# Optimization experiments

Measured on AMD Instinct MI355X. Metric: run time of the kernel, lower is better.

Reference implementation:

```python
import jax, jax.numpy as jnp
from jax import lax

D_MODEL = 1024
BATCH = 32
SEQ = 2048
DEPTH = 2
DEC_BATCH = 8
DEC_SEQ = 32
PAST_LEN = 2048

CHUNK = 64
N_MIXERS = 2
N_LAYERS_A = (DEPTH + 1) // 2
N_LAYERS_B = DEPTH // 2
EPS = 1e-6
NEG_INF = -1e30

A_HEADS = 16
A_HEAD_DIM = D_MODEL // A_HEADS
A_BAND_CHUNKS = 8
A_WINDOW = A_BAND_CHUNKS * CHUNK
REL_CLIP = 128

B_HEADS = 16
B_NOPE = 64
B_ROPE = 32
B_VDIM = 64
KV_LORA = 256
Q_LORA = 384
B_IN = Q_LORA + KV_LORA + B_ROPE + B_HEADS * B_VDIM
ROPE_THETA = 10000.0
Q_BLOCK = 128


def rms_norm(x, g):
    xf = x.astype(jnp.float32)
    y = xf * lax.rsqrt(jnp.mean(xf * xf, axis=-1, keepdims=True) + EPS)
    return (y * g.astype(jnp.float32)).astype(x.dtype)


def ada_norm(x, c, g, w_ada, b_ada):
    mod = jax.nn.silu(c) @ w_ada + b_ada
    shift, scale, gate = jnp.split(mod[:, None, :], 3, axis=-1)
    return rms_norm(x, g) * (1 + scale) + shift, gate


def rotary(x, pos):
    half = x.shape[-1] // 2
    inv = ROPE_THETA ** (-jnp.arange(half, dtype=jnp.float32) / half)
    ang = pos.astype(jnp.float32)[:, None] * inv[None, :]
    cos = jnp.cos(ang)[:, None, :]
    sin = jnp.sin(ang)[:, None, :]
    xf = x.astype(jnp.float32)
    x1, x2 = xf[..., :half], xf[..., half:]
    return jnp.concatenate([x1 * cos - x2 * sin, x2 * cos + x1 * sin], -1).astype(x.dtype)


def chunk_mask(qpos, kpos, n_prev):
    qc = (qpos // CHUNK)[:, None]
    kc = (kpos // CHUNK)[None, :]
    m = (kc <= qc) & (kpos[None, :] >= 0)
    if n_prev is not None:
        m = m & (kc >= qc - n_prev)
    return m


def rel_bias(table, qpos, kpos):
    rel = jnp.clip(qpos[:, None] - kpos[None, :], -REL_CLIP, REL_CLIP) + REL_CLIP
    return table[:, rel].astype(jnp.float32)


def attend(q, k, v, bias, mask, scale):
    s = jnp.einsum('bqhd,bkhd->bhqk', q, k).astype(jnp.float32) * scale
    if bias is not None:
        s = s + bias[None]
    s = jnp.where(mask[None, None], s, NEG_INF)
    p = jax.nn.softmax(s, axis=-1).astype(v.dtype)
    return jnp.einsum('bhqk,bkhd->bqhd', p, v)


def a_project(h, w_in, g_q, g_k):
    B, L, _ = h.shape
    q, k, v, z = jnp.split(h @ w_in, 4, axis=-1)
    q = rms_norm(q.reshape(B, L, A_HEADS, A_HEAD_DIM), g_q)
    k = rms_norm(k.reshape(B, L, A_HEADS, A_HEAD_DIM), g_k)
    v = v.reshape(B, L, A_HEADS, A_HEAD_DIM)
    return q, k, v, z


def a_prompt(h, w_in, g_q, g_k, table, w_out):
    B, S, _ = h.shape
    q, k, v, z = a_project(h, w_in, g_q, g_k)
    n_chunks = S // CHUNK
    pad = A_WINDOW
    band = A_WINDOW + CHUNK
    kp = jnp.pad(k, ((0, 0), (pad, 0), (0, 0), (0, 0)))
    vp = jnp.pad(v, ((0, 0), (pad, 0), (0, 0), (0, 0)))
    qc = q.reshape(B, n_chunks, CHUNK, A_HEADS, A_HEAD_DIM).transpose(1, 0, 2, 3, 4)
    q_off = jnp.arange(CHUNK, dtype=jnp.int32)
    k_off = jnp.arange(band, dtype=jnp.int32)
    scale = A_HEAD_DIM ** -0.5

    def one_chunk(args):
        ci, qi = args
        start = ci * CHUNK
        kb = lax.dynamic_slice_in_dim(kp, start, band, axis=1)
        vb = lax.dynamic_slice_in_dim(vp, start, band, axis=1)
        qpos = start + q_off
        kpos = start - pad + k_off
        return attend(qi, kb, vb, rel_bias(table, qpos, kpos),
                      chunk_mask(qpos, kpos, A_BAND_CHUNKS), scale)

    o = lax.map(one_chunk, (jnp.arange(n_chunks, dtype=jnp.int32), qc))
    o = o.transpose(1, 0, 2, 3, 4).reshape(B, S, A_HEADS * A_HEAD_DIM)
    y = (o * jax.nn.silu(z)) @ w_out
    rows = min(A_WINDOW, S)
    return y, k[:, S - rows:], v[:, S - rows:]


def a_sample(h, cache_k, cache_v, w_in, g_q, g_k, table, w_out):
    B, T, _ = h.shape
    q, k, v, z = a_project(h, w_in, g_q, g_k)
    n_cache = cache_k.shape[1]
    kk = jnp.concatenate([cache_k, k], axis=1)
    vv = jnp.concatenate([cache_v, v], axis=1)
    qpos = PAST_LEN + jnp.arange(T, dtype=jnp.int32)
    kpos = jnp.concatenate([PAST_LEN - n_cache + jnp.arange(n_cache, dtype=jnp.int32), qpos])
    o = attend(q, kk, vv, rel_bias(table, qpos, kpos),
               chunk_mask(qpos, kpos, A_BAND_CHUNKS), A_HEAD_DIM ** -0.5)
    y = (o.reshape(B, T, A_HEADS * A_HEAD_DIM) * jax.nn.silu(z)) @ w_out
    return y, k, v


def mla_inputs(h, pos, w_in, g_cq, w_uq, g_ckv, g_qn, g_qr, g_kr):
    B, L, _ = h.shape
    c_q, c_kv, k_r, z = jnp.split(h @ w_in, [Q_LORA, Q_LORA + KV_LORA, Q_LORA + KV_LORA + B_ROPE], axis=-1)
    q = (rms_norm(c_q, g_cq) @ w_uq).reshape(B, L, B_HEADS, B_NOPE + B_ROPE)
    q = jnp.concatenate([rms_norm(q[..., :B_NOPE], g_qn),
                         rotary(rms_norm(q[..., B_NOPE:], g_qr), pos)], axis=-1)
    c_kv = rms_norm(c_kv, g_ckv)
    k_r = rotary(rms_norm(k_r, g_kr)[:, :, None, :], pos)[:, :, 0, :]
    return q, c_kv, k_r, z


def mla_keys(c_kv, k_r, w_ukv, g_kn):
    B, L, _ = c_kv.shape
    kv = (c_kv @ w_ukv).reshape(B, L, B_HEADS, B_NOPE + B_VDIM)
    k = jnp.concatenate([rms_norm(kv[..., :B_NOPE], g_kn),
                         jnp.broadcast_to(k_r[:, :, None, :], (B, L, B_HEADS, B_ROPE))], axis=-1)
    return k, kv[..., B_NOPE:]


def b_prompt(h, w_in, g_cq, w_uq, g_ckv, w_ukv, g_qn, g_qr, g_kn, g_kr, w_out):
    B, S, _ = h.shape
    pos = jnp.arange(S, dtype=jnp.int32)
    q, c_kv, k_r, z = mla_inputs(h, pos, w_in, g_cq, w_uq, g_ckv, g_qn, g_qr, g_kr)
    k, v = mla_keys(c_kv, k_r, w_ukv, g_kn)
    n_blocks = S // Q_BLOCK
    qb = q.reshape(B, n_blocks, Q_BLOCK, B_HEADS, B_NOPE + B_ROPE).transpose(1, 0, 2, 3, 4)
    q_off = jnp.arange(Q_BLOCK, dtype=jnp.int32)
    scale = (B_NOPE + B_ROPE) ** -0.5

    def one_block(args):
        bi, qi = args
        qpos = bi * Q_BLOCK + q_off
        return attend(qi, k, v, None, chunk_mask(qpos, pos, None), scale)

    o = lax.map(one_block, (jnp.arange(n_blocks, dtype=jnp.int32), qb))
    o = o.transpose(1, 0, 2, 3, 4).reshape(B, S, B_HEADS * B_VDIM)
    y = (o * jax.nn.silu(z)) @ w_out
    return y, c_kv, k_r


def b_sample(h, cache_ckv, cache_kr, w_in, g_cq, w_uq, g_ckv, w_ukv, g_qn, g_qr, g_kn, g_kr, w_out):
    B, T, _ = h.shape
    qpos = PAST_LEN + jnp.arange(T, dtype=jnp.int32)
    q, c_kv, k_r, z = mla_inputs(h, qpos, w_in, g_cq, w_uq, g_ckv, g_qn, g_qr, g_kr)
    k, v = mla_keys(jnp.concatenate([cache_ckv, c_kv], axis=1),
                    jnp.concatenate([cache_kr, k_r], axis=1), w_ukv, g_kn)
    kpos = jnp.arange(PAST_LEN + T, dtype=jnp.int32)
    o = attend(q, k, v, None, chunk_mask(qpos, kpos, None), (B_NOPE + B_ROPE) ** -0.5)
    y = (o.reshape(B, T, B_HEADS * B_VDIM) * jax.nn.silu(z)) @ w_out
    return y, c_kv, k_r


def setup_inputs(seed: int = 0) -> dict:
    key = jax.random.key(seed)
    ks = jax.random.split(key, 32)
    f32 = jnp.float32

    def nrm(k, shape, s):
        return jax.random.normal(k, shape, f32) * s

    def gain(k, shape):
        return 1.0 + 0.02 * jax.random.normal(k, shape, f32)

    a_cache = min(A_WINDOW, PAST_LEN)
    D = D_MODEL
    return {
        "x_prompt": nrm(ks[0], (BATCH, SEQ, D), 1.0),
        "x_sample": nrm(ks[1], (DEC_BATCH, DEC_SEQ, D), 1.0),
        "cache_a_k": nrm(ks[2], (N_LAYERS_A, DEC_BATCH, a_cache, A_HEADS, A_HEAD_DIM), 1.0),
        "cache_a_v": nrm(ks[3], (N_LAYERS_A, DEC_BATCH, a_cache, A_HEADS, A_HEAD_DIM), 1.0),
        "cache_mla_ckv": nrm(ks[4], (N_LAYERS_B, DEC_BATCH, PAST_LEN, KV_LORA), 1.0),
        "cache_mla_krope": nrm(ks[5], (N_LAYERS_B, DEC_BATCH, PAST_LEN, B_ROPE), 1.0),
        "c_prompt": nrm(ks[6], (BATCH, D), 1.0),
        "c_sample": nrm(ks[7], (DEC_BATCH, D), 1.0),
        "norm_g": gain(ks[8], (DEPTH, D)),
        "ada_w": nrm(ks[9], (DEPTH, D, 3 * D), 0.5 * D ** -0.5),
        "ada_b": nrm(ks[10], (DEPTH, 3 * D), 0.02),
        "a_w_in": nrm(ks[11], (N_LAYERS_A, D, 4 * D), D ** -0.5),
        "a_g_q": gain(ks[12], (N_LAYERS_A, A_HEAD_DIM)),
        "a_g_k": gain(ks[13], (N_LAYERS_A, A_HEAD_DIM)),
        "a_rel_bias": nrm(ks[14], (N_LAYERS_A, A_HEADS, 2 * REL_CLIP + 1), 0.5),
        "a_w_out": nrm(ks[15], (N_LAYERS_A, D, D), D ** -0.5),
        "b_w_in": nrm(ks[16], (N_LAYERS_B, D, B_IN), D ** -0.5),
        "b_g_cq": gain(ks[17], (N_LAYERS_B, Q_LORA)),
        "b_w_uq": nrm(ks[18], (N_LAYERS_B, Q_LORA, B_HEADS * (B_NOPE + B_ROPE)), Q_LORA ** -0.5),
        "b_g_ckv": gain(ks[19], (N_LAYERS_B, KV_LORA)),
        "b_w_ukv": nrm(ks[20], (N_LAYERS_B, KV_LORA, B_HEADS * (B_NOPE + B_VDIM)), KV_LORA ** -0.5),
        "b_g_qn": gain(ks[21], (N_LAYERS_B, B_NOPE)),
        "b_g_qr": gain(ks[22], (N_LAYERS_B, B_ROPE)),
        "b_g_kn": gain(ks[23], (N_LAYERS_B, B_NOPE)),
        "b_g_kr": gain(ks[24], (N_LAYERS_B, B_ROPE)),
        "b_w_out": nrm(ks[25], (N_LAYERS_B, B_HEADS * B_VDIM, D), (B_HEADS * B_VDIM) ** -0.5),
    }


def reference(x_prompt, x_sample, cache_a_k, cache_a_v, cache_mla_ckv, cache_mla_krope,
              c_prompt, c_sample, norm_g, ada_w, ada_b,
# ... rest of the reference not shown
```

## Files before the change

kernel.hip:

```cpp
#include <hip/hip_runtime.h>
#include <hip/hip_cooperative_groups.h>
#include <cstdio>
#include <cstdint>
namespace cg = cooperative_groups;
#ifndef MULTI_LAUNCH
#define MULTI_LAUNCH 0
#endif
constexpr int DMODEL = 1024, NBP = 32, SEQ = 2048, NBS = 8, TS = 32;
constexpr int MP = NBP * SEQ;
constexpr int M1 = MP + NBS * TS;
constexpr int SA_STRIDE = 576;
constexpr int RA = MP + NBS * SA_STRIDE;
constexpr int SB_STRIDE = 2112;
constexpr int R2 = MP + NBS * SB_STRIDE;
constexpr float EPSN = 1e-6f;
constexpr float LOG2E = 1.4426950408889634f;
constexpr float QSCALE_A = 0.125f * LOG2E;
constexpr float QSCALE_B = 0.10206207261596575f * LOG2E;
namespace pg8 {
#define PG8_LAS __attribute__((address_space(3)))
typedef unsigned short bf16_t;
typedef short bf16x8 __attribute__((ext_vector_type(8)));
typedef float f32x4 __attribute__((ext_vector_type(4)));
typedef unsigned u32x4 __attribute__((ext_vector_type(4)));
// ... 123 lines not shown
        cur = nxt; cA = nA; cB = nB; ++ui;
        if constexpr (ALIGN_EPI) { if (wr == 1) PG8_BAR; }
    }
    PG8_WAIT_V(0);
    if constexpr (!ALIGN_EPI) { if (wr == 0) PG8_BAR; }
    PG8_BAR;
    if constexpr (Epi::AFTER_DRAIN) { E.fused(acc, cur, wr, wc, fr, fq, lds, wid, lane); S.done(cur); }
#undef PG8_SA
#undef PG8_SB
#undef PG8_STAGE
#undef PG8_LDA
#undef PG8_LDB
#undef PG8_MMA
#undef PG8_WAIT_V
#undef PG8_WAIT_L
#undef PG8_BAR
#undef PG8_SCHED
}
typedef unsigned u32x2 __attribute__((ext_vector_type(2)));
typedef float f32x2 __attribute__((ext_vector_type(2)));
typedef __bf16 bf16x2_t __attribute__((ext_vector_type(2)));
__device__ __forceinline__ unsigned pkbf(float lo, float hi) { f32x2 v = {lo, hi}; bf16x2_t b = __builtin_convertvector(v, bf16x2_t); return __builtin_bit_cast(unsigned, b); }
__device__ __forceinline__ u32x2 pk4(f32x4 v) { u32x2 r; r.x = pkbf(v[0], v[1]); r.y = pkbf(v[2], v[3]); return r; }
__device__ __forceinline__ float silu_f(float v) { return v * __builtin_amdgcn_rcpf(1.f + __expf(-v)); }
__device__ __forceinline__ f32x4 silu4(f32x4 v) { f32x4 o; o[0] = silu_f(v[0]); o[1] = silu_f(v[1]); o[2] = silu_f(v[2]); o[3] = silu_f(v[3]); return o; }
__device__ __forceinline__ float ssq4(f32x4 v) { return (v[0] * v[0] + v[1] * v[1]) + (v[2] * v[2] + v[3] * v[3]); }
__device__ __forceinline__ float red_fq(float s) { s += __shfl_xor(s, 16); s += __shfl_xor(s, 32); return s; }

struct EpiAin {
    static constexpr bool PERM = false, AFTER_DRAIN = false;
    bf16_t *Q, *K, *V, *Z; const float *gq, *gk; float *okp, *ovp, *oks, *ovs;
    __device__ __forceinline__ void operator()(const f32x4 (&acc)[2][2][4][2], const Unit& u, int wr, int wc, int fr, int fq) const {
        const int sec = u.pn >> 2, head = (u.pn & 3) * 4 + wc, cb = head * 64 + 4 * fq;
        f32x4 g[2][2];
#pragma unroll
        for (int bj = 0; bj < 2; ++bj)
#pragma unroll
            for (int n = 0; n < 2; ++n) g[bj][n] = (sec < 2) ? *(const f32x4*)((sec == 0 ? gq : gk) + 32 * bj + 16 * n + 4 * fq) : (f32x4){1.f, 1.f, 1.f, 1.f};
#pragma unroll
        for (int ai = 0; ai < 2; ++ai)
#pragma unroll
            for (int m = 0; m < 4; ++m) {
                const int row = u.pm * BM + ai * HALF + wr * 64 + m * 16 + fr;
                f32x4 v[2][2];
#pragma unroll
                for (int bj = 0; bj < 2; ++bj)
#pragma unroll
                    for (int n = 0; n < 2; ++n) v[bj][n] = acc[ai][bj][m][n];
                if (sec < 2) {
                    float s = (ssq4(v[0][0]) + ssq4(v[0][1])) + (ssq4(v[1][0]) + ssq4(v[1][1]));
                    s = red_fq(s);
                    const float r = rsqrtf(s * (1.f / 64.f) + EPSN) * (sec == 0 ? QSCALE_A : 1.f);
#pragma unroll
                    for (int bj = 0; bj < 2; ++bj)
#pragma unroll
                        for (int n = 0; n < 2; ++n) v[bj][n] = v[bj][n] * g[bj][n] * r;
                } else if (sec == 3) {
#pragma unroll
                    for (int bj = 0; bj < 2; ++bj)
#pragma unroll
                        for (int n = 0; n < 2; ++n) v[bj][n] = silu4(v[bj][n]);
                }
                if (sec == 0 || sec == 3) {
                    bf16_t* d = (sec == 0 ? Q : Z) + (size_t)row * 1024 + cb;
#pragma unroll
                    for (int bj = 0; bj < 2; ++bj)
#pragma unroll
                        for (int n = 0; n < 2; ++n) *(u32x2*)(d + 32 * bj + 16 * n) = pk4(v[bj][n]);
                } else {
                    size_t drow; float* of = nullptr;
                    if (row < MP) { drow = (size_t)row; const int pos = row & (SEQ - 1); if (pos >= SEQ - 512) of = (sec == 1 ? okp : ovp) + ((size_t)((row >> 11) * 512 + pos - (SEQ - 512))) * 1024; }
                    else { const int rs = row - MP; drow = (size_t)MP + (size_t)(rs >> 5) * SA_STRIDE + 512 + (rs & 31); of = (sec == 1 ? oks : ovs) + (size_t)rs * 1024; }
                    bf16_t* d = (sec == 1 ? K : V) + drow * 1024 + cb;
#pragma unroll
                    for (int bj = 0; bj < 2; ++bj)
#pragma unroll
                        for (int n = 0; n < 2; ++n) { *(u32x2*)(d + 32 * bj + 16 * n) = pk4(v[bj][n]); if (of) *(f32x4*)(of + cb + 32 * bj + 16 * n) = v[bj][n]; }
                }
                asm volatile("" ::: "memory");
            }
    }
};
struct EpiRes {
    static constexpr bool PERM = false, AFTER_DRAIN = false;
    const float *xp, *xs; float *yp, *ys; const float* gate;
    bf16_t* YG; const float* G1; float* ssq;
    const bf16_t* xb; bf16_t* yb;
    __device__ __forceinline__ void operator()(const f32x4 (&acc)[2][2][4][2], const Unit& u, int wr, int wc, int fr, int fq) const {
        const int cb = u.pn * 256 + wc * 64 + 4 * fq;
#pragma unroll
        for (int ai = 0; ai < 2; ++ai)
#pragma unroll
            for (int m = 0; m < 4; ++m) {
                const int row = u.pm * BM + ai * HALF + wr * 64 + m * 16 + fr;
                const float* xi; float* yo; int bb;
                if (row < MP) { xi = xp + (size_t)row * 1024; yo = yp + (size_t)row * 1024; bb = row >> 11; }
                else { const int rs = row - MP; xi = xs + (size_t)rs * 1024; yo = ys + (size_t)rs * 1024; bb = NBP + (rs >> 5); }
                const float* gp = gate + (size_t)bb * 3072;
                float sq = 0.f;
#pragma unroll
                for (int bj = 0; bj < 2; ++bj)
#pragma unroll
                    for (int n = 0; n < 2; ++n) { const int c = cb + 32 * bj + 16 * n;
                        f32x4 xv;
                        if (xb) { const u32x2 w = *(const u32x2*)(xb + (size_t)row * 1024 + c); xv = (f32x4){__uint_as_float(w.x << 16), __uint_as_float(w.x & 0xffff0000u), __uint_as_float(w.y << 16), __uint_as_float(w.y & 0xffff0000u)}; }
                        else xv = *(const f32x4*)(xi + c);
                        const f32x4 o = xv + *(const f32x4*)(gp + c) * acc[ai][bj][m][n];
                        if (yb) *(u32x2*)(yb + (size_t)row * 1024 + c) = pk4(o); else *(f32x4*)(yo + c) = o;
                        if (YG) { sq += ssq4(o); *(u32x2*)(YG + (size_t)row * 1024 + c) = pk4(o * *(const f32x4*)(G1 + (size_t)bb * 1024 + c)); } }
                if (YG) { sq = red_fq(sq); if (fq == 0) atomicAdd(ssq + row, sq); }
                asm volatile("" ::: "memory");
            }
    }
};
struct EpiBin {
    static constexpr bool PERM = false, AFTER_DRAIN = false;
    bf16_t* Z; bf16_t* CQ; bf16_t* CKV; float* RAW2; const float* ssq; const float* SW; const float* gcq; const float* gckv; float* ssqq; float* ssqkv;
    __device__ __forceinline__ void operator()(const f32x4 (&acc)[2][2][4][2], const Unit& u, int wr, int wc, int fr, int fq) const {
        const int cb = u.pn * 256 + wc * 64 + 4 * fq;
        const int sidx = (u.pn - 4) * 4 + wc;
#pragma unroll
        for (int ai = 0; ai < 2; ++ai)
#pragma unroll
            for (int m = 0; m < 4; ++m) {
                const int row = u.pm * BM + ai * HALF + wr * 64 + m * 16 + fr;
                const int bb = row < MP ? (row >> 11) : NBP + ((row - MP) >> 5);
                const float r = rsqrtf(ssq[row] * (1.f / 1024.f) + EPSN);
                const float* sw = SW + (size_t)bb * 1792;
                f32x4 v[2][2];
#pragma unroll
                for (int bj = 0; bj < 2; ++bj)
#pragma unroll
                    for (int n = 0; n < 2; ++n) v[bj][n] = acc[ai][bj][m][n] * r + *(const f32x4*)(sw + cb + 32 * bj + 16 * n);
                if (u.pn < 4) {
#pragma unroll
                    for (int bj = 0; bj < 2; ++bj)
#pragma unroll
                        for (int n = 0; n < 2; ++n) *(u32x2*)(Z + (size_t)row * 1024 + cb + 32 * bj + 16 * n) = pk4(silu4(v[bj][n]));
                } else if (sidx < 10) {
                    float sq = (ssq4(v[0][0]) + ssq4(v[0][1])) + (ssq4(v[1][0]) + ssq4(v[1][1]));
                    sq = red_fq(sq);
                    if (sidx < 6) {
                        const int c0 = cb - 1024;
                        if (fq == 0) atomicAdd(ssqq + row, sq);
#pragma unroll
                        for (int bj = 0; bj < 2; ++bj)
#pragma unroll
                            for (int n = 0; n < 2; ++n) { const int c = c0 + 32 * bj + 16 * n; *(u32x2*)(CQ + (size_t)row * 384 + c) = pk4(v[bj][n] * *(const f32x4*)(gcq + c)); }
                    } else {
                        const int c0 = cb - 1408;
                        const size_t drow = row < MP ? (size_t)row : (size_t)MP + (size_t)((row - MP) >> 5) * SB_STRIDE + 2048 + ((row - MP) & 31);
                        if (fq == 0) atomicAdd(ssqkv + row, sq);
#pragma unroll
                        for (int bj = 0; bj < 2; ++bj)
#pragma unroll
                            for (int n = 0; n < 2; ++n) { const int c = c0 + 32 * bj + 16 * n; *(u32x2*)(CKV + drow * 256 + c) = pk4(v[bj][n] * *(const f32x4*)(gckv + c)); }
                    }
                } else if (sidx == 10) {
#pragma unroll
                    for (int n = 0; n < 2; ++n) *(f32x4*)(RAW2 + (size_t)row * 32 + 4 * fq + 16 * n) = v[0][n];
                }
                asm volatile("" ::: "memory");
            }
    }
};
struct EpiUq {
    static constexpr bool PERM = false, AFTER_DRAIN = false;
    bf16_t* Q; const float *gqn, *gqr, *CS; const float* ssqq;
    __device__ __forceinline__ void operator()(const f32x4 (&acc)[2][2][4][2], const Unit& u, int wr, int wc, int fr, int fq) const {
        if (u.pn < 4) {
            const int head = u.pn * 4 + wc;
#pragma unroll
            for (int ai = 0; ai < 2; ++ai)
#pragma unroll
                for (int m = 0; m < 4; ++m) {
                    const int row = u.pm * BM + ai * HALF + wr * 64 + m * 16 + fr;
                    float s = (ssq4(acc[ai][0][m][0]) + ssq4(acc[ai][0][m][1])) + (ssq4(acc[ai][1][m][0]) + ssq4(acc[ai][1][m][1]));
                    s = red_fq(s);
                    const float rq = rsqrtf(ssqq[row] * (1.f / 384.f) + EPSN);
                    const float r = rsqrtf(s * rq * rq * (1.f / 64.f) + EPSN) * rq * QSCALE_B;
                    bf16_t* d = Q + (size_t)row * 1536 + head * 96 + 4 * fq;
#pragma unroll
                    for (int bj = 0; bj < 2; ++bj)
#pragma unroll
                        for (int n = 0; n < 2; ++n) *(u32x2*)(d + 32 * bj + 16 * n) = pk4(acc[ai][bj][m][n] * *(const f32x4*)(gqn + 32 * bj + 16 * n + 4 * fq) * r);
                    asm volatile("" ::: "memory");
                }
        } else {
#pragma unroll
            for (int ai = 0; ai < 2; ++ai)
#pragma unroll
                for (int m = 0; m < 4; ++m) {
                    const int row = u.pm * BM + ai * HALF + wr * 64 + m * 16 + fr;
                    const int pos = row < MP ? (row & (SEQ - 1)) : SEQ + ((row - MP) & 31);
                    const float rq = rsqrtf(ssqq[row] * (1.f / 384.f) + EPSN);
#pragma unroll
                    for (int bj = 0; bj < 2; ++bj) {
                        const int hr = (u.pn - 4) * 8 + wc * 2 + bj;
                        float s = ssq4(acc[ai][bj][m][0]) + ssq4(acc[ai][bj][m][1]);
                        s = red_fq(s);
                        const float r = rsqrtf(s * rq * rq * (1.f / 32.f) + EPSN) * rq;
                        const f32x4 x1 = acc[ai][bj][m][0] * *(const f32x4*)(gqr + 4 * fq) * r, x2 = acc[ai][bj][m][1] * *(const f32x4*)(gqr + 16 + 4 * fq) * r;
                        const f32x4 cs = *(const f32x4*)(CS + pos * 32 + 4 * fq), sn = *(const f32x4*)(CS + pos * 32 + 16 + 4 * fq);
                        bf16_t* d = Q + (size_t)row * 1536 + hr * 96 + 64 + 4 * fq;
                        *(u32x2*)d = pk4((x1 * cs - x2 * sn) * QSCALE_B); *(u32x2*)(d + 16) = pk4((x2 * cs + x1 * sn) * QSCALE_B);
                        asm volatile("" ::: "memory");
                    }
                }
        }
    }
};
struct EpiUkv {
    static constexpr bool PERM = false, AFTER_DRAIN = false;
    bf16_t *KN, *VB; const float* gkn; const float* ssqkv;
    __device__ __forceinline__ void operator()(const f32x4 (&acc)[2][2][4][2], const Unit& u, int wr, int wc, int fr, int fq) const {
        const bool isk = u.pn < 4; const int head = (u.pn & 3) * 4 + wc;
#pragma unroll
        for (int ai = 0; ai < 2; ++ai)
#pragma unroll
            for (int m = 0; m < 4; ++m) {
                const int row = u.pm * BM + ai * HALF + wr * 64 + m * 16 + fr;
                float rs = 1.f;
                if (u.pm < MP / BM) rs = rsqrtf(ssqkv[row] * (1.f / 256.f) + EPSN);
                else { const int q_ = row - MP, bs_ = q_ / SB_STRIDE, rr_ = q_ - bs_ * SB_STRIDE; if (rr_ >= 2048 && rr_ < 2080) rs = rsqrtf(ssqkv[MP + bs_ * TS + rr_ - 2048] * (1.f / 256.f) + EPSN); }
                float r = rs;
                if (isk) { float s = (ssq4(acc[ai][0][m][0]) + ssq4(acc[ai][0][m][1])) + (ssq4(acc[ai][1][m][0]) + ssq4(acc[ai][1][m][1])); s = red_fq(s); r = rsqrtf(s * rs * rs * (1.f / 64.f) + EPSN) * rs; }
                bf16_t* d = (isk ? KN : VB) + (size_t)row * 1024 + head * 64 + 4 * fq;
#pragma unroll
                for (int bj = 0; bj < 2; ++bj)
#pragma unroll
                    for (int n = 0; n < 2; ++n) { const f32x4 gg = isk ? *(const f32x4*)(gkn + 32 * bj + 16 * n + 4 * fq) : (f32x4){1.f, 1.f, 1.f, 1.f}; *(u32x2*)(d + 32 * bj + 16 * n) = pk4(acc[ai][bj][m][n] * gg * r); }
                asm volatile("" ::: "memory");
            }
    }
};
}
namespace at {
#define ALAS __attribute__((address_space(3)))
typedef unsigned short bf16_t;
typedef short bf16x8 __attribute__((ext_vector_type(8)));
typedef short s16x4 __attribute__((ext_vector_type(4)));
typedef float f32x16 __attribute__((ext_vector_type(16)));
typedef float f32x4 __attribute__((ext_vector_type(4)));
typedef unsigned u32x4 __attribute__((ext_vector_type(4)));
typedef unsigned u32x2 __attribute__((ext_vector_type(2)));
constexpr int KROW = 144, VROW = 144, RROW = 80;
constexpr int KBUF = 64 * KROW, VBUF = 64 * VROW, RBUF = 64 * RROW, STAGE = KBUF + VBUF + RBUF;
constexpr int NSTAGE = 2, TBL_OFF = NSTAGE * STAGE, LDS_BYTES = TBL_OFF + 1280;
struct AttnUnit { int qrow0, nq, krow0, nt, lastvalid, head, c0, tf; };
__device__ __forceinline__ int crow(int r, int hi) { return (r & 3) + 8 * (r >> 2) + 4 * hi; }

template <bool MLA>
__device__ __forceinline__ void attn_unit(ALAS unsigned char* lds, const AttnUnit u, const bf16_t* __restrict__ Q, const bf16_t* __restrict__ Kn, const bf16_t* __restrict__ Kr,
                                          const bf16_t* __restrict__ V, const bf16_t* __restrict__ Z, bf16_t* __restrict__ U, const float* __restrict__ tbl) {
    int tid_ = threadIdx.x; asm volatile("" : "+v"(tid_));
    const int tid = tid_, lane = tid & 63, wid = __builtin_amdgcn_readfirstlane(tid >> 6), l32 = lane & 31, hi = lane >> 5;
    const int ci = wid >> 1, qh = wid & 1;
    const bool active = ci * 64 + qh * 32 < u.nq;
    const int cq = u.c0 + ci;
    constexpr int QS = MLA ? 1536 : 1024, HS = MLA ? 96 : 64, ND0 = MLA ? 6 : 4;
    constexpr float THR = 8.f;
    ALAS float* tb = (ALAS float*)(lds + TBL_OFF);
    if (!MLA) { if (tid < 320) tb[tid] = tid < 257 ? (tbl[(size_t)u.head * 257 + tid] - tbl[(size_t)u.head * 257 + 256]) * LOG2E : 0.f; }
    const int qrow = u.qrow0 + (active ? ci * 64 + qh * 32 : 0) + l32;
    bf16x8 qf[ND0];
#pragma unroll
    for (int d0 = 0; d0 < ND0; ++d0) qf[d0] = *(const bf16x8*)(Q + (size_t)qrow * QS + u.head * HS + d0 * 16 + hi * 8);
    const char* kbase = (const char*)(Kn + (size_t)u.krow0 * 1024 + u.head * 64);
    const char* vbase = (const char*)(V + (size_t)u.krow0 * 1024 + u.head * 64);
    const char* rbase = MLA ? (const char*)(Kr + (size_t)u.krow0 * 32) : nullptr;
    const unsigned koff = (unsigned)(((tid >> 3) * 1024 + (tid & 7) * 8) * 2);
// ... 59 lines not shown
        bf16x8 pk[4]; \
        _Pragma("unroll") for (int j = 0; j < 4; ++j) { u32x4 w; const int b = j >> 1, r0 = 8 * (j & 1); \
            w.x = pg8::pkbf(p[b][r0 + 0], p[b][r0 + 1]); w.y = pg8::pkbf(p[b][r0 + 2], p[b][r0 + 3]); w.z = pg8::pkbf(p[b][r0 + 4], p[b][r0 + 5]); w.w = pg8::pkbf(p[b][r0 + 6], p[b][r0 + 7]); \
            pk[j] = __builtin_bit_cast(bf16x8, w); } \
        _Pragma("unroll") for (int j = 0; j < 4; ++j) { \
            o0 = __builtin_amdgcn_mfma_f32_32x32x16_bf16(vf_[0][j], pk[j], o0, 0, 0, 0); \
            o1 = __builtin_amdgcn_mfma_f32_32x32x16_bf16(vf_[1][j], pk[j], o1, 0, 0, 0); \
            } } while (0)
#define AT_TAKE(t) (active && (u.tf + (t)) <= cq && (MLA || (u.tf + (t)) >= cq - 8))
    AT_GLOAD(0, 0); AT_SWRITE(0, 0);
    __syncthreads();
    for (int ti = 0; ti < u.nt; ++ti) {
        const bool more = ti + 1 < u.nt;
        if (more) AT_GLOAD(ti + 1, 0);
        if (AT_TAKE(ti)) { AT_QK(ti, ti & 1); AT_SMPV(ti, ti & 1); }
        if (more) AT_SWRITE((ti + 1) & 1, 0);
        __syncthreads();
    }
#undef AT_QK
#undef AT_SMPV
#undef AT_TAKE
    if (active) {
        const float inv = 1.f / (lrun + __shfl_xor(lrun, 32));
        const size_t ob = (size_t)qrow * 1024 + u.head * 64 + 4 * hi;
#pragma unroll
        for (int dblk = 0; dblk < 2; ++dblk)
#pragma unroll
            for (int g = 0; g < 4; ++g) {
                const u32x2 zz = *(const u32x2*)(Z + ob + 32 * dblk + 8 * g);
                const float z0 = __uint_as_float(zz.x << 16), z1 = __uint_as_float(zz.x & 0xffff0000u), z2 = __uint_as_float(zz.y << 16), z3 = __uint_as_float(zz.y & 0xffff0000u);
                const f32x16& o = dblk == 0 ? o0 : o1;
                u32x2 w; w.x = pg8::pkbf(o[4 * g + 0] * inv * z0, o[4 * g + 1] * inv * z1); w.y = pg8::pkbf(o[4 * g + 2] * inv * z2, o[4 * g + 3] * inv * z3);
                *(u32x2*)(U + ob + 32 * dblk + 8 * g) = w;
            }
    }
#undef AT_GLOAD
#undef AT_SWRITE
}
__device__ __forceinline__ bool prompt_unit(int k, int G, int bid, int& bh, int& qb) {
    if (G == 256) { if (k >= 16) return false; const int x = bid & 7, j = bid >> 3; bh = (4 * k + (j >> 3)) * 8 + x; qb = ((j & 7) + k) & 7; return true; }
    const int u = bid + k * G; if (u >= 4096) return false; bh = u >> 3; qb = u & 7; return true;
}
}
#define LAS __attribute__((address_space(3)))
typedef unsigned short bf16;
typedef unsigned v4u __attribute__((ext_vector_type(4)));
typedef unsigned v2u __attribute__((ext_vector_type(2)));
typedef float f32x4 __attribute__((ext_vector_type(4)));
constexpr size_t MiB = 1u << 20;
constexpr size_t WS_MOD = 0;
constexpr size_t MOD_BYTES = 2 * 40 * 3072 * 4;
constexpr size_t WS_BAR = 1 * MiB - 16384;
constexpr size_t WS_CS = 1 * MiB;
constexpr size_t WS_G1 = 2 * MiB;
constexpr size_t WS_SW = 2 * MiB + 256 * 1024;
constexpr size_t WS_SSQ = 3 * MiB;
constexpr size_t WS_SSQQ = 3 * MiB + 320 * 1024, WS_SSQKV = 3 * MiB + 640 * 1024;
// ... 9 lines not shown
constexpr size_t WS_Y1B = WS_X + 694 * MiB;
constexpr size_t WS_END = WS_Y1B + 129 * MiB;
static_assert((size_t)M1 * 1024 * 2 <= 129 * MiB && (size_t)RA * 1024 * 2 <= 138 * MiB && (size_t)M1 * 768 * 4 <= 193 * MiB && (size_t)M1 * 384 * 2 <= 49 * MiB && (size_t)R2 * 1024 * 2 <= 161 * MiB, "ws map");
static_assert((size_t)R2 * 256 * 2 <= 41 * MiB && (size_t)R2 * 32 * 2 <= 6 * MiB && WS_ZA + 129 * MiB <= WS_END && WS_VB + 161 * MiB <= WS_END && WS_END <= 1024 * MiB, "ws map");
constexpr size_t O_YP = 0, O_YS = 67108864, O_AKP = 67371008, O_AVP = 84148224, O_AKS = 100925440, O_AVS = 101187584, O_CKVP = 101449728, O_KRP = 118226944, O_CKVS = 120324096, O_KRS = 120389632;
constexpr int LDS_TOTAL = 147456, LDS_MISC = 131072 + 320;
static_assert(at::LDS_BYTES <= LDS_TOTAL && pg8::STAGE_BYTES <= LDS_TOTAL, "LDS");

__device__ __forceinline__ float wave_sum(float v) {
#pragma unroll
    for (int o = 1; o < 64; o <<= 1) v += __shfl_xor(v, o);
    return v;
}
__device__ __forceinline__ unsigned pk2(float lo, float hi) { return pg8::pkbf(lo, hi); }
__device__ __forceinline__ int src_col(int gemm, int g) {
    const int lc = ((g >> 3) * 8 + (g & 3) * 2 + ((g >> 2) & 1)) * 32;
    switch (gemm) {
    case 2: if (lc < 1024) return 672 + lc; if (lc < 1408) return lc - 1024; if (lc < 1664) return 384 + (lc - 1408); if (lc < 1696) return 640 + (lc - 1664); return -1;
    case 3: if (lc < 1024) return (lc >> 6) * 96 + (lc & 63); return ((lc - 1024) >> 5) * 96 + 64;
    case 4: if (lc < 1024) return (lc >> 6) * 128 + (lc & 63); return ((lc - 1024) >> 6) * 128 + 64 + (lc & 63);
    default: return lc;
    }
}
__device__ __forceinline__ void transpose_item(const float* W, int K, int Nsrc, int sc, bf16* WT, int g, int k0, LAS float* scr, int lane) {
#pragma unroll 8
    for (int i = 0; i < 32; ++i) { const int kk = 2 * i + (lane >> 5); scr[kk * 33 + (lane & 31)] = sc >= 0 ? W[(size_t)(k0 + kk) * Nsrc + sc + (lane & 31)] : 0.f; }
    asm volatile("s_waitcnt lgkmcnt(0)" ::: "memory");
    const int c = lane & 7;
#pragma unroll
    for (int j = 0; j < 4; ++j) { const int n = (lane >> 3) + 8 * j; const LAS float* s = scr + (8 * c) * 33 + n;
        v4u o; o.x = pk2(s[0 * 33], s[1 * 33]); o.y = pk2(s[2 * 33], s[3 * 33]); o.z = pk2(s[4 * 33], s[5 * 33]); o.w = pk2(s[6 * 33], s[7 * 33]);
        *(v4u*)(WT + (size_t)(32 * g + n) * K + k0 + 8 * c) = o; }
    asm volatile("s_waitcnt lgkmcnt(0)" ::: "memory");
}
__device__ __forceinline__ void cvt8(const float* s, bf16* d) { const f32x4 a = *(const f32x4*)s, b = *(const f32x4*)(s + 4); v4u o; o.x = pk2(a[0], a[1]); o.y = pk2(a[2], a[3]); o.z = pk2(b[0], b[1]); o.w = pk2(b[2], b[3]); *(v4u*)d = o; }

#define GAS __attribute__((address_space(1)))
#define RLX_AGENT __ATOMIC_RELAXED, __HIP_MEMORY_SCOPE_AGENT
#define XB_TMO      128
#define XB_XCNT(j)  (256  + 64 * (j))
#define XB_XSUB(j)  (1280 + 64 * (j))
#define XB_XGEN(j)  (2304 + 64 * (j))
#define XB_TOP      3328
#define XB_TOPGEN   3392
#define XCD_BAR_WORDS 3456
#define XB_SPIN_CAP (1u << 18)

__device__ __forceinline__ unsigned xb_ld(unsigned* p)              { return __hip_atomic_load(p, __ATOMIC_RELAXED, __HIP_MEMORY_SCOPE_AGENT); }
__device__ __forceinline__ unsigned xb_add(unsigned* p, unsigned v) { return __hip_atomic_fetch_add(p, v, __ATOMIC_RELAXED, __HIP_MEMORY_SCOPE_AGENT); }
// ... 108 lines not shown
#ifndef PROBE_REP
#define PROBE_REP 0
#endif
#define REP(k) for (int rep_ = 0; rep_ < 1 + ((PROBE_REP >> (k)) & 1); ++rep_)
#define IN(k) (((PHMASK >> (k)) & 1) && lo <= (k) && (k) < hi)
typedef const __attribute__((address_space(4))) Args* KArgs;
#define PHASE_ARGS() KArgs A = (KArgs)__builtin_amdgcn_kernarg_segment_ptr(); asm volatile("" : "+s"(A)); unsigned char* ws = A->ws; float* out = A->out; (void)ws; (void)out
#define WSP(T, off) ((T*)(ws + (off)))
#define SEAM(k) do { if (IN(k) && IN((k) + 1)) { xcd_barrier(bar); } } while (0)

    if (IN(0)) REP(0) {
        PHASE_ARGS();
        float* mod = WSP(float, WS_MOD); float* CS = WSP(float, WS_CS);
        bf16 *W_AIN = WSP(bf16, WS_W_AIN), *W_AOUT = WSP(bf16, WS_W_AOUT), *W_BIN = WSP(bf16, WS_W_BIN), *W_UQ = WSP(bf16, WS_W_UQ), *W_UKV = WSP(bf16, WS_W_UKV), *W_BOUT = WSP(bf16, WS_W_BOUT);
        bf16 *KA = WSP(bf16, WS_KA), *VA = WSP(bf16, WS_VA), *CKV = WSP(bf16, WS_CKV), *KR = WSP(bf16, WS_KR);
        {
            LAS float* scr = (LAS float*)(lds + wave * 10240);
            constexpr int I0 = 16 * 128, I1 = 16 * 32, I2 = 16 * 56, I3 = 6 * 48, I4 = 4 * 64, I5 = 16 * 32;
            for (int it = gw; it < I0 + I1 + I2 + I3 + I4 + I5; it += NGW) {
                int r = it;
                if (r < I0) { const int g = r % 128; transpose_item(A->in[11], 1024, 4096, src_col(0, g), W_AIN, g, (r / 128) * 64, scr, lane); continue; } r -= I0;
                if (r < I1) { const int g = r % 32; transpose_item(A->in[15], 1024, 1024, src_col(1, g), W_AOUT, g, (r / 32) * 64, scr, lane); continue; } r -= I1;
                if (r < I2) { const int g = r % 56; transpose_item(A->in[16], 1024, 1696, src_col(2, g), W_BIN, g, (r / 56) * 64, scr, lane); continue; } r -= I2;
                if (r < I3) { const int g = r % 48; transpose_item(A->in[18], 384, 1536, src_col(3, g), W_UQ, g, (r / 48) * 64, scr, lane); continue; } r -= I3;
                if (r < I4) { const int g = r % 64; transpose_item(A->in[20], 256, 2048, src_col(4, g), W_UKV, g, (r / 64) * 64, scr, lane); continue; } r -= I4;
                { const int g = r % 32; transpose_item(A->in[25], 1024, 1024, src_col(5, g), W_BOUT, g, (r / 32) * 64, scr, lane); }
            }
        }
        for (int it = bid; it < 2 * 48; it += G) {
            const int l = it / 48, jb = it % 48;
            LAS float* sl = (LAS float*)(lds + wave * 10240);
            float acc[40];
#pragma unroll
            for (int b = 0; b < 40; ++b) acc[b] = 0.f;
            for (int pass = 0; pass < 2; ++pass) {
                const int k0 = (wave + 8 * pass) * 64;
                for (int e = lane; e < 40 * 64; e += 64) { const int bb = e >> 6, k = e & 63; const float c = bb < NBP ? A->in[6][(size_t)bb * 1024 + k0 + k] : A->in[7][(size_t)(bb - NBP) * 1024 + k0 + k]; sl[e] = c / (1.f + __expf(-c)); }
                asm volatile("s_waitcnt lgkmcnt(0)" ::: "memory");
                const float* W = A->in[9] + (size_t)l * 1024 * 3072 + (size_t)k0 * 3072 + jb * 64 + lane;
                for (int k = 0; k < 64; k += 4) {
                    const float w0 = W[(size_t)k * 3072], w1 = W[(size_t)(k + 1) * 3072], w2 = W[(size_t)(k + 2) * 3072], w3 = W[(size_t)(k + 3) * 3072];
#pragma unroll
                    for (int b = 0; b < 40; ++b) { const f32x4 sv = *(const LAS f32x4*)(sl + b * 64 + k); acc[b] += (sv[0] * w0 + sv[1] * w1) + (sv[2] * w2 + sv[3] * w3); }
                }
                asm volatile("s_waitcnt lgkmcnt(0)" ::: "memory");
            }
            __syncthreads();
// ... 207 lines not shown
```

Baseline: 3.030 ms.

## Permute GEMM epilogue columns for 16-byte stores and stage attention output via LDS

Turns on the PERM column permutation in the GEMM epilogues, so each lane owns 8 contiguous output columns and can write them as one 16-byte bf16 store instead of two 8-byte stores. The gain vectors and weight-transpose column order are adjusted to match, including a partial permutation for the W_UQ rope columns. The attention output is now staged through a per-wave LDS tile so the Z-gate multiply and the final store use coalesced 16-byte global accesses. This adds LDS footprint and extra LDS round-trips, and relies on the permutation being consistent across every producer and consumer.

```diff
diff --git a/kernel.hip b/kernel.hip
--- a/kernel.hip
+++ b/kernel.hip
@@ -169,21 +169,22 @@
 typedef __bf16 bf16x2_t __attribute__((ext_vector_type(2)));
 __device__ __forceinline__ unsigned pkbf(float lo, float hi) { f32x2 v = {lo, hi}; bf16x2_t b = __builtin_convertvector(v, bf16x2_t); return __builtin_bit_cast(unsigned, b); }
 __device__ __forceinline__ u32x2 pk4(f32x4 v) { u32x2 r; r.x = pkbf(v[0], v[1]); r.y = pkbf(v[2], v[3]); return r; }
+__device__ __forceinline__ void st8(bf16_t* d, f32x4 a, f32x4 b) { u32x4 w; w.x = pkbf(a[0], a[1]); w.y = pkbf(a[2], a[3]); w.z = pkbf(b[0], b[1]); w.w = pkbf(b[2], b[3]); *(u32x4*)d = w; }
 __device__ __forceinline__ float silu_f(float v) { return v * __builtin_amdgcn_rcpf(1.f + __expf(-v)); }
 __device__ __forceinline__ f32x4 silu4(f32x4 v) { f32x4 o; o[0] = silu_f(v[0]); o[1] = silu_f(v[1]); o[2] = silu_f(v[2]); o[3] = silu_f(v[3]); return o; }
 __device__ __forceinline__ float ssq4(f32x4 v) { return (v[0] * v[0] + v[1] * v[1]) + (v[2] * v[2] + v[3] * v[3]); }
 __device__ __forceinline__ float red_fq(float s) { s += __shfl_xor(s, 16); s += __shfl_xor(s, 32); return s; }
 
 struct EpiAin {
-    static constexpr bool PERM = false, AFTER_DRAIN = false;
+    static constexpr bool PERM = true, AFTER_DRAIN = false;
     bf16_t *Q, *K, *V, *Z; const float *gq, *gk; float *okp, *ovp, *oks, *ovs;
     __device__ __forceinline__ void operator()(const f32x4 (&acc)[2][2][4][2], const Unit& u, int wr, int wc, int fr, int fq) const {
-        const int sec = u.pn >> 2, head = (u.pn & 3) * 4 + wc, cb = head * 64 + 4 * fq;
+        const int sec = u.pn >> 2, head = (u.pn & 3) * 4 + wc, cb = head * 64 + 8 * fq;
         f32x4 g[2][2];
 #pragma unroll
         for (int bj = 0; bj < 2; ++bj)
 #pragma unroll
-            for (int n = 0; n < 2; ++n) g[bj][n] = (sec < 2) ? *(const f32x4*)((sec == 0 ? gq : gk) + 32 * bj + 16 * n + 4 * fq) : (f32x4){1.f, 1.f, 1.f, 1.f};
+            for (int n = 0; n < 2; ++n) g[bj][n] = (sec < 2) ? *(const f32x4*)((sec == 0 ? gq : gk) + 32 * bj + 4 * n + 8 * fq) : (f32x4){1.f, 1.f, 1.f, 1.f};
 #pragma unroll
         for (int ai = 0; ai < 2; ++ai)
 #pragma unroll
@@ -211,30 +212,26 @@
                 if (sec == 0 || sec == 3) {
                     bf16_t* d = (sec == 0 ? Q : Z) + (size_t)row * 1024 + cb;
 #pragma unroll
-                    for (int bj = 0; bj < 2; ++bj)
-#pragma unroll
-                        for (int n = 0; n < 2; ++n) *(u32x2*)(d + 32 * bj + 16 * n) = pk4(v[bj][n]);
+                    for (int bj = 0; bj < 2; ++bj) st8(d + 32 * bj, v[bj][0], v[bj][1]);
                 } else {
                     size_t drow; float* of = nullptr;
                     if (row < MP) { drow = (size_t)row; const int pos = row & (SEQ - 1); if (pos >= SEQ - 512) of = (sec == 1 ? okp : ovp) + ((size_t)((row >> 11) * 512 + pos - (SEQ - 512))) * 1024; }
                     else { const int rs = row - MP; drow = (size_t)MP + (size_t)(rs >> 5) * SA_STRIDE + 512 + (rs & 31); of = (sec == 1 ? oks : ovs) + (size_t)rs * 1024; }
                     bf16_t* d = (sec == 1 ? K : V) + drow * 1024 + cb;
 #pragma unroll
-                    for (int bj = 0; bj < 2; ++bj)
-#pragma unroll
-                        for (int n = 0; n < 2; ++n) { *(u32x2*)(d + 32 * bj + 16 * n) = pk4(v[bj][n]); if (of) *(f32x4*)(of + cb + 32 * bj + 16 * n) = v[bj][n]; }
+                    for (int bj = 0; bj < 2; ++bj) { st8(d + 32 * bj, v[bj][0], v[bj][1]); if (of) { *(f32x4*)(of + cb + 32 * bj) = v[bj][0]; *(f32x4*)(of + cb + 32 * bj + 4) = v[bj][1]; } }
                 }
                 asm volatile("" ::: "memory");
             }
     }
 };
 struct EpiRes {
-    static constexpr bool PERM = false, AFTER_DRAIN = false;
+    static constexpr bool PERM = true, AFTER_DRAIN = false;
     const float *xp, *xs; float *yp, *ys; const float* gate;
     bf16_t* YG; const float* G1; float* ssq;
     const bf16_t* xb; bf16_t* yb;
     __device__ __forceinline__ void operator()(const f32x4 (&acc)[2][2][4][2], const Unit& u, int wr, int wc, int fr, int fq) const {
-        const int cb = u.pn * 256 + wc * 64 + 4 * fq;
+        const int cb = u.pn * 256 + wc * 64 + 8 * fq;
 #pragma unroll
         for (int ai = 0; ai < 2; ++ai)
 #pragma unroll
@@ -246,25 +243,25 @@
                 const float* gp = gate + (size_t)bb * 3072;
                 float sq = 0.f;
 #pragma unroll
-                for (int bj = 0; bj < 2; ++bj)
-#pragma unroll
-                    for (int n = 0; n < 2; ++n) { const int c = cb + 32 * bj + 16 * n;
-                        f32x4 xv;
-                        if (xb) { const u32x2 w = *(const u32x2*)(xb + (size_t)row * 1024 + c); xv = (f32x4){__uint_as_float(w.x << 16), __uint_as_float(w.x & 0xffff0000u), __uint_as_float(w.y << 16), __uint_as_float(w.y & 0xffff0000u)}; }
-                        else xv = *(const f32x4*)(xi + c);
-                        const f32x4 o = xv + *(const f32x4*)(gp + c) * acc[ai][bj][m][n];
-                        if (yb) *(u32x2*)(yb + (size_t)row * 1024 + c) = pk4(o); else *(f32x4*)(yo + c) = o;
-                        if (YG) { sq += ssq4(o); *(u32x2*)(YG + (size_t)row * 1024 + c) = pk4(o * *(const f32x4*)(G1 + (size_t)bb * 1024 + c)); } }
+                for (int bj = 0; bj < 2; ++bj) { const int c = cb + 32 * bj;
+                    f32x4 x0, x1;
+                    if (xb) { const u32x4 w = *(const u32x4*)(xb + (size_t)row * 1024 + c);
+                        x0 = (f32x4){__uint_as_float(w.x << 16), __uint_as_float(w.x & 0xffff0000u), __uint_as_float(w.y << 16), __uint_as_float(w.y & 0xffff0000u)};
+                        x1 = (f32x4){__uint_as_float(w.z << 16), __uint_as_float(w.z & 0xffff0000u), __uint_as_float(w.w << 16), __uint_as_float(w.w & 0xffff0000u)}; }
+                    else { x0 = *(const f32x4*)(xi + c); x1 = *(const f32x4*)(xi + c + 4); }
+                    const f32x4 o0 = x0 + *(const f32x4*)(gp + c) * acc[ai][bj][m][0], o1 = x1 + *(const f32x4*)(gp + c + 4) * acc[ai][bj][m][1];
+                    if (yb) st8(yb + (size_t)row * 1024 + c, o0, o1); else { *(f32x4*)(yo + c) = o0; *(f32x4*)(yo + c + 4) = o1; }
+                    if (YG) { sq += ssq4(o0) + ssq4(o1); const float* gg = G1 + (size_t)bb * 1024 + c; st8(YG + (size_t)row * 1024 + c, o0 * *(const f32x4*)gg, o1 * *(const f32x4*)(gg + 4)); } }
                 if (YG) { sq = red_fq(sq); if (fq == 0) atomicAdd(ssq + row, sq); }
                 asm volatile("" ::: "memory");
             }
     }
 };
 struct EpiBin {
-    static constexpr bool PERM = false, AFTER_DRAIN = false;
+    static constexpr bool PERM = true, AFTER_DRAIN = false;
     bf16_t* Z; bf16_t* CQ; bf16_t* CKV; float* RAW2; const float* ssq; const float* SW; const float* gcq; const float* gckv; float* ssqq; float* ssqkv;
     __device__ __forceinline__ void operator()(const f32x4 (&acc)[2][2][4][2], const Unit& u, int wr, int wc, int fr, int fq) const {
-        const int cb = u.pn * 256 + wc * 64 + 4 * fq;
+        const int cb = u.pn * 256 + wc * 64 + 8 * fq;
         const int sidx = (u.pn - 4) * 4 + wc;
 #pragma unroll
         for (int ai = 0; ai < 2; ++ai)
@@ -278,12 +275,10 @@
 #pragma unroll
                 for (int bj = 0; bj < 2; ++bj)
 #pragma unroll
-                    for (int n = 0; n < 2; ++n) v[bj][n] = acc[ai][bj][m][n] * r + *(const f32x4*)(sw + cb + 32 * bj + 16 * n);
+                    for (int n = 0; n < 2; ++n) v[bj][n] = acc[ai][bj][m][n] * r + *(const f32x4*)(sw + cb + 32 * bj + 4 * n);
                 if (u.pn < 4) {
 #pragma unroll
-                    for (int bj = 0; bj < 2; ++bj)
-#pragma unroll
-                        for (int n = 0; n < 2; ++n) *(u32x2*)(Z + (size_t)row * 1024 + cb + 32 * bj + 16 * n) = pk4(silu4(v[bj][n]));
+                    for (int bj = 0; bj < 2; ++bj) st8(Z + (size_t)row * 1024 + cb + 32 * bj, silu4(v[bj][0]), silu4(v[bj][1]));
                 } else if (sidx < 10) {
                     float sq = (ssq4(v[0][0]) + ssq4(v[0][1])) + (ssq4(v[1][0]) + ssq4(v[1][1]));
                     sq = red_fq(sq);
@@ -291,28 +286,24 @@
                         const int c0 = cb - 1024;
                         if (fq == 0) atomicAdd(ssqq + row, sq);
 #pragma unroll
-                        for (int bj = 0; bj < 2; ++bj)
-#pragma unroll
-                            for (int n = 0; n < 2; ++n) { const int c = c0 + 32 * bj + 16 * n; *(u32x2*)(CQ + (size_t)row * 384 + c) = pk4(v[bj][n] * *(const f32x4*)(gcq + c)); }
+                        for (int bj = 0; bj < 2; ++bj) { const int c = c0 + 32 * bj; st8(CQ + (size_t)row * 384 + c, v[bj][0] * *(const f32x4*)(gcq + c), v[bj][1] * *(const f32x4*)(gcq + c + 4)); }
                     } else {
                         const int c0 = cb - 1408;
                         const size_t drow = row < MP ? (size_t)row : (size_t)MP + (size_t)((row - MP) >> 5) * SB_STRIDE + 2048 + ((row - MP) & 31);
                         if (fq == 0) atomicAdd(ssqkv + row, sq);
 #pragma unroll
-                        for (int bj = 0; bj < 2; ++bj)
-#pragma unroll
-                            for (int n = 0; n < 2; ++n) { const int c = c0 + 32 * bj + 16 * n; *(u32x2*)(CKV + drow * 256 + c) = pk4(v[bj][n] * *(const f32x4*)(gckv + c)); }
+                        for (int bj = 0; bj < 2; ++bj) { const int c = c0 + 32 * bj; st8(CKV + drow * 256 + c, v[bj][0] * *(const f32x4*)(gckv + c), v[bj][1] * *(const f32x4*)(gckv + c + 4)); }
                     }
                 } else if (sidx == 10) {
 #pragma unroll
-                    for (int n = 0; n < 2; ++n) *(f32x4*)(RAW2 + (size_t)row * 32 + 4 * fq + 16 * n) = v[0][n];
+                    for (int n = 0; n < 2; ++n) *(f32x4*)(RAW2 + (size_t)row * 32 + 8 * fq + 4 * n) = v[0][n];
                 }
                 asm volatile("" ::: "memory");
             }
     }
 };
 struct EpiUq {
-    static constexpr bool PERM = false, AFTER_DRAIN = false;
+    static constexpr bool PERM = true, AFTER_DRAIN = false;
     bf16_t* Q; const float *gqn, *gqr, *CS; const float* ssqq;
     __device__ __forceinline__ void operator()(const f32x4 (&acc)[2][2][4][2], const Unit& u, int wr, int wc, int fr, int fq) const {
         if (u.pn < 4) {
@@ -326,11 +317,9 @@
                     s = red_fq(s);
                     const float rq = rsqrtf(ssqq[row] * (1.f / 384.f) + EPSN);
                     const float r = rsqrtf(s * rq * rq * (1.f / 64.f) + EPSN) * rq * QSCALE_B;
-                    bf16_t* d = Q + (size_t)row * 1536 + head * 96 + 4 * fq;
-#pragma unroll
-                    for (int bj = 0; bj < 2; ++bj)
-#pragma unroll
-                        for (int n = 0; n < 2; ++n) *(u32x2*)(d + 32 * bj + 16 * n) = pk4(acc[ai][bj][m][n] * *(const f32x4*)(gqn + 32 * bj + 16 * n + 4 * fq) * r);
+                    bf16_t* d = Q + (size_t)row * 1536 + head * 96 + 8 * fq;
+#pragma unroll
+                    for (int bj = 0; bj < 2; ++bj) st8(d + 32 * bj, acc[ai][bj][m][0] * *(const f32x4*)(gqn + 32 * bj + 8 * fq) * r, acc[ai][bj][m][1] * *(const f32x4*)(gqn + 32 * bj + 4 + 8 * fq) * r);
                     asm volatile("" ::: "memory");
                 }
         } else {
@@ -358,7 +347,7 @@
     }
 };
 struct EpiUkv {
-    static constexpr bool PERM = false, AFTER_DRAIN = false;
+    static constexpr bool PERM = true, AFTER_DRAIN = false;
     bf16_t *KN, *VB; const float* gkn; const float* ssqkv;
     __device__ __forceinline__ void operator()(const f32x4 (&acc)[2][2][4][2], const Unit& u, int wr, int wc, int fr, int fq) const {
         const bool isk = u.pn < 4; const int head = (u.pn & 3) * 4 + wc;
@@ -372,11 +361,10 @@
                 else { const int q_ = row - MP, bs_ = q_ / SB_STRIDE, rr_ = q_ - bs_ * SB_STRIDE; if (rr_ >= 2048 && rr_ < 2080) rs = rsqrtf(ssqkv[MP + bs_ * TS + rr_ - 2048] * (1.f / 256.f) + EPSN); }
                 float r = rs;
                 if (isk) { float s = (ssq4(acc[ai][0][m][0]) + ssq4(acc[ai][0][m][1])) + (ssq4(acc[ai][1][m][0]) + ssq4(acc[ai][1][m][1])); s = red_fq(s); r = rsqrtf(s * rs * rs * (1.f / 64.f) + EPSN) * rs; }
-                bf16_t* d = (isk ? KN : VB) + (size_t)row * 1024 + head * 64 + 4 * fq;
-#pragma unroll
-                for (int bj = 0; bj < 2; ++bj)
-#pragma unroll
-                    for (int n = 0; n < 2; ++n) { const f32x4 gg = isk ? *(const f32x4*)(gkn + 32 * bj + 16 * n + 4 * fq) : (f32x4){1.f, 1.f, 1.f, 1.f}; *(u32x2*)(d + 32 * bj + 16 * n) = pk4(acc[ai][bj][m][n] * gg * r); }
+                bf16_t* d = (isk ? KN : VB) + (size_t)row * 1024 + head * 64 + 8 * fq;
+#pragma unroll
+                for (int bj = 0; bj < 2; ++bj) { const f32x4 g0 = isk ? *(const f32x4*)(gkn + 32 * bj + 8 * fq) : (f32x4){1.f, 1.f, 1.f, 1.f}, g1 = isk ? *(const f32x4*)(gkn + 32 * bj + 4 + 8 * fq) : (f32x4){1.f, 1.f, 1.f, 1.f};
+                    st8(d + 32 * bj, acc[ai][bj][m][0] * g0 * r, acc[ai][bj][m][1] * g1 * r); }
                 asm volatile("" ::: "memory");
             }
     }
@@ -393,7 +381,8 @@
 typedef unsigned u32x2 __attribute__((ext_vector_type(2)));
 constexpr int KROW = 144, VROW = 144, RROW = 80;
 constexpr int KBUF = 64 * KROW, VBUF = 64 * VROW, RBUF = 64 * RROW, STAGE = KBUF + VBUF + RBUF;
-constexpr int NSTAGE = 2, TBL_OFF = NSTAGE * STAGE, LDS_BYTES = TBL_OFF + 1280;
+constexpr int NSTAGE = 2, TBL_OFF = NSTAGE * STAGE, OSTG_OFF = 49152, OSTG_WAVE = 32 * 272, LDS_BYTES = OSTG_OFF + 8 * OSTG_WAVE;
+static_assert(TBL_OFF + 1280 <= OSTG_OFF, "attention LDS map");
 struct AttnUnit { int qrow0, nq, krow0, nt, lastvalid, head, c0, tf; };
 __device__ __forceinline__ int crow(int r, int hi) { return (r & 3) + 8 * (r >> 2) + 4 * hi; }
 
@@ -499,17 +488,23 @@
 #undef AT_TAKE
     if (active) {
         const float inv = 1.f / (lrun + __shfl_xor(lrun, 32));
-        const size_t ob = (size_t)qrow * 1024 + u.head * 64 + 4 * hi;
+        ALAS unsigned char* ot = lds + OSTG_OFF + wid * OSTG_WAVE;
 #pragma unroll
         for (int dblk = 0; dblk < 2; ++dblk)
 #pragma unroll
-            for (int g = 0; g < 4; ++g) {
-                const u32x2 zz = *(const u32x2*)(Z + ob + 32 * dblk + 8 * g);
-                const float z0 = __uint_as_float(zz.x << 16), z1 = __uint_as_float(zz.x & 0xffff0000u), z2 = __uint_as_float(zz.y << 16), z3 = __uint_as_float(zz.y & 0xffff0000u);
-                const f32x16& o = dblk == 0 ? o0 : o1;
-                u32x2 w; w.x = pg8::pkbf(o[4 * g + 0] * inv * z0, o[4 * g + 1] * inv * z1); w.y = pg8::pkbf(o[4 * g + 2] * inv * z2, o[4 * g + 3] * inv * z3);
-                *(u32x2*)(U + ob + 32 * dblk + 8 * g) = w;
-            }
+            for (int g = 0; g < 4; ++g) { const f32x16& o = dblk == 0 ? o0 : o1;
+                *(ALAS f32x4*)(ot + l32 * 272 + (32 * dblk + 8 * g + 4 * hi) * 4) = (f32x4){o[4 * g + 0] * inv, o[4 * g + 1] * inv, o[4 * g + 2] * inv, o[4 * g + 3] * inv}; }
+        asm volatile("s_waitcnt lgkmcnt(0)" ::: "memory");
+        const size_t rb = (size_t)(qrow - l32) * 1024 + u.head * 64 + (lane & 7) * 8;
+#pragma unroll
+        for (int i = 0; i < 4; ++i) { const int r = i * 8 + (lane >> 3);
+            const f32x4 a0 = *(const ALAS f32x4*)(ot + r * 272 + (lane & 7) * 32), a1 = *(const ALAS f32x4*)(ot + r * 272 + (lane & 7) * 32 + 16);
+            const u32x4 zz = *(const u32x4*)(Z + rb + (size_t)r * 1024);
+            u32x4 w;
+            w.x = pg8::pkbf(a0[0] * __uint_as_float(zz.x << 16), a0[1] * __uint_as_float(zz.x & 0xffff0000u)); w.y = pg8::pkbf(a0[2] * __uint_as_float(zz.y << 16), a0[3] * __uint_as_float(zz.y & 0xffff0000u));
+            w.z = pg8::pkbf(a1[0] * __uint_as_float(zz.z << 16), a1[1] * __uint_as_float(zz.z & 0xffff0000u)); w.w = pg8::pkbf(a1[2] * __uint_as_float(zz.w << 16), a1[3] * __uint_as_float(zz.w & 0xffff0000u));
+            *(u32x4*)(U + rb + (size_t)r * 1024) = w; }
+        asm volatile("s_waitcnt lgkmcnt(0)" ::: "memory");
     }
 #undef AT_GLOAD
 #undef AT_SWRITE
@@ -565,9 +560,10 @@
     default: return lc;
     }
 }
-__device__ __forceinline__ void transpose_item(const float* W, int K, int Nsrc, int sc, bf16* WT, int g, int k0, LAS float* scr, int lane) {
+__device__ __forceinline__ void transpose_item(const float* W, int K, int Nsrc, int sc, bf16* WT, int g, int k0, LAS float* scr, int lane, bool cperm = false) {
+    const int jl = lane & 31, sj = cperm ? 16 * ((jl >> 2) & 1) + 4 * (jl >> 3) + (jl & 3) : jl;
 #pragma unroll 8
-    for (int i = 0; i < 32; ++i) { const int kk = 2 * i + (lane >> 5); scr[kk * 33 + (lane & 31)] = sc >= 0 ? W[(size_t)(k0 + kk) * Nsrc + sc + (lane & 31)] : 0.f; }
+    for (int i = 0; i < 32; ++i) { const int kk = 2 * i + (lane >> 5); scr[kk * 33 + (lane & 31)] = sc >= 0 ? W[(size_t)(k0 + kk) * Nsrc + sc + sj] : 0.f; }
     asm volatile("s_waitcnt lgkmcnt(0)" ::: "memory");
     const int c = lane & 7;
 #pragma unroll
@@ -722,7 +718,7 @@
                 if (r < I0) { const int g = r % 128; transpose_item(A->in[11], 1024, 4096, src_col(0, g), W_AIN, g, (r / 128) * 64, scr, lane); continue; } r -= I0;
                 if (r < I1) { const int g = r % 32; transpose_item(A->in[15], 1024, 1024, src_col(1, g), W_AOUT, g, (r / 32) * 64, scr, lane); continue; } r -= I1;
                 if (r < I2) { const int g = r % 56; transpose_item(A->in[16], 1024, 1696, src_col(2, g), W_BIN, g, (r / 56) * 64, scr, lane); continue; } r -= I2;
-                if (r < I3) { const int g = r % 48; transpose_item(A->in[18], 384, 1536, src_col(3, g), W_UQ, g, (r / 48) * 64, scr, lane); continue; } r -= I3;
+                if (r < I3) { const int g = r % 48; transpose_item(A->in[18], 384, 1536, src_col(3, g), W_UQ, g, (r / 48) * 64, scr, lane, g >= 32); continue; } r -= I3;
                 if (r < I4) { const int g = r % 64; transpose_item(A->in[20], 256, 2048, src_col(4, g), W_UKV, g, (r / 64) * 64, scr, lane); continue; } r -= I4;
                 { const int g = r % 32; transpose_item(A->in[25], 1024, 1024, src_col(5, g), W_BOUT, g, (r / 32) * 64, scr, lane); }
             }
```

New measurement: 2.793 ms. -7.8%, faster.
